# Kernel tuning notes

Measured on AMD Instinct MI355X. Metric: run time of the kernel, lower is better.

Reference implementation:

```python
import math
import jax, jax.numpy as jnp
from jax import lax

D_MODEL = 2048
BATCH = 16
SEQ = 256
DEPTH = 2
DEC_BATCH = 2
DEC_SEQ = 2048
PAST_LEN = 256

GRID_W = 64
N_MIXERS = 2
N_A_LAYERS = (DEPTH + N_MIXERS - 1) // N_MIXERS
N_B_LAYERS = DEPTH // N_MIXERS
N_SUB = 3
A_HEAD_DIM = 128
A_HEADS = D_MODEL // A_HEAD_DIM
A_KV_HEADS = 4
B_QK_DIM = 64
B_V_DIM = 2 * B_QK_DIM
B_HEADS = D_MODEL // B_V_DIM
D_FF = ((8 * D_MODEL // 3 + 127) // 128) * 128
ROPE_THETA = 10000.0
Q_BLOCK = 128
EPS = 1e-6
MACARON_WEIGHT = 0.5
DEEPNORM_ALPHA = (2 * DEPTH) ** 0.25
DEEPNORM_BETA = (8 * DEPTH) ** -0.25


def layer_norm(x, g, b):
    xf = x.astype(jnp.float32)
    mu = jnp.mean(xf, -1, keepdims=True)
    xc = xf - mu
    var = jnp.mean(xc * xc, -1, keepdims=True)
    return (xc * lax.rsqrt(var + EPS) * g + b).astype(x.dtype)


def rms_norm(x, g):
    xf = x.astype(jnp.float32)
    return (xf * lax.rsqrt(jnp.mean(xf * xf, -1, keepdims=True) + EPS) * g).astype(x.dtype)


def modulation(cond, w, b):
    m = jax.nn.silu(cond) @ w + b
    return m.reshape(cond.shape[0], N_SUB, 3, D_MODEL)


def modulate(x, m, s):
    shift = m[:, s, 0][:, None, :]
    scale = m[:, s, 1][:, None, :]
    gate = m[:, s, 2][:, None, :]
    return x * (1 + scale) + shift, gate


def post_norm(x, out, g, b):
    return layer_norm(DEEPNORM_ALPHA * x + out, g, b)


def swiglu(h, w_in, w_out):
    gu = h @ w_in
    g, u = jnp.split(gu, 2, axis=-1)
    return (jax.nn.silu(g) * u) @ w_out


def ffn_sublayer(x, m, s, w_in, w_out, g, b):
    h, gate = modulate(x, m, s)
    return post_norm(x, MACARON_WEIGHT * gate * swiglu(h, w_in, w_out), g, b)


def axial_rope(rows, dim):
    row = jnp.repeat(jnp.arange(rows, dtype=jnp.float32), GRID_W)
    col = jnp.tile(jnp.arange(GRID_W, dtype=jnp.float32), rows)
    quarter = dim // 4
    inv = ROPE_THETA ** (-jnp.arange(quarter, dtype=jnp.float32) / quarter)
    ang = jnp.concatenate([row[:, None] * inv, col[:, None] * inv], axis=-1)
    return jnp.cos(ang), jnp.sin(ang)


def apply_rope(x, cos, sin):
    shp = (cos.shape[0],) + (1,) * (x.ndim - 3) + (cos.shape[-1],)
    cos = cos.reshape(shp)
    sin = sin.reshape(shp)
    xf = x.astype(jnp.float32)
    half = x.shape[-1] // 2
    x1, x2 = xf[..., :half], xf[..., half:]
    return jnp.concatenate([x1 * cos - x2 * sin, x2 * cos + x1 * sin], axis=-1).astype(x.dtype)


def split_query_blocks(q):
    bsz, s = q.shape[0], q.shape[1]
    return q.reshape(bsz, s // Q_BLOCK, Q_BLOCK, *q.shape[2:]).swapaxes(0, 1)


def merge_query_blocks(o):
    nb, bsz, qb = o.shape[0], o.shape[1], o.shape[2]
    return o.swapaxes(0, 1).reshape(bsz, nb * qb, *o.shape[3:])


def gqa_attention(q, k, v):
    bsz, s, h, d = q.shape
    kvh = k.shape[2]
    qg = q.reshape(bsz, s, kvh, h // kvh, d)
    scale = d ** -0.5

    def block(qb):
        sc = jnp.einsum('bqhgd,bkhd->bhgqk', qb, k).astype(jnp.float32) * scale
        p = jax.nn.softmax(sc, axis=-1).astype(v.dtype)
        return jnp.einsum('bhgqk,bkhd->bqhgd', p, v)

    o = lax.map(block, split_query_blocks(qg))
    return merge_query_blocks(o).reshape(bsz, s, h * d)


def diff_attention(q, k, v, lam):
    scale = q.shape[-1] ** -0.5

    def block(qb):
        sc = jnp.einsum('bqhcd,bkhcd->cbhqk', qb, k).astype(jnp.float32) * scale
        p = jax.nn.softmax(sc, axis=-1)
        w = (p[0] - lam * p[1]).astype(v.dtype)
        return jnp.einsum('bhqk,bkhd->bqhd', w, v)

    o = lax.map(block, split_query_blocks(q))
    return merge_query_blocks(o)


def mixer_a_qkv(h, w_qkv, qn, kn):
    bsz, s, _ = h.shape
    qkv = h @ w_qkv
    q, k, v = jnp.split(qkv, [A_HEADS * A_HEAD_DIM, (A_HEADS + A_KV_HEADS) * A_HEAD_DIM], axis=-1)
    q = rms_norm(q.reshape(bsz, s, A_HEADS, A_HEAD_DIM), qn)
    k = rms_norm(k.reshape(bsz, s, A_KV_HEADS, A_HEAD_DIM), kn)
    v = v.reshape(bsz, s, A_KV_HEADS, A_HEAD_DIM)
    return q, k, v


def mixer_b_qkv(h, w_qkv):
    bsz, s, _ = h.shape
    qk_w = B_HEADS * 2 * B_QK_DIM
    q, k, v = jnp.split(h @ w_qkv, [qk_w, 2 * qk_w], axis=-1)
    q = q.reshape(bsz, s, B_HEADS, 2, B_QK_DIM)
    k = k.reshape(bsz, s, B_HEADS, 2, B_QK_DIM)
    v = v.reshape(bsz, s, B_HEADS, B_V_DIM)
    return q, k, v


def diff_lambda_init(layer_idx):
    return 0.8 - 0.6 * math.exp(-0.3 * layer_idx)


def diff_lambda(lam_p, lambda_init):
    lp = lam_p.astype(jnp.float32)
    return jnp.exp(jnp.sum(lp[0] * lp[1])) - jnp.exp(jnp.sum(lp[2] * lp[3])) + lambda_init


def diff_output(o, subln_g, lambda_init, w_o):
    bsz, s = o.shape[0], o.shape[1]
    o = rms_norm(o, subln_g) * (1.0 - lambda_init)
    return o.reshape(bsz, s, B_HEADS * B_V_DIM) @ w_o


def setup_inputs(seed: int = 0) -> dict:
    key = jax.random.key(seed)
    ks = jax.random.split(key, 24)
    f32 = jnp.float32
    nrm = lambda k, shp, sc: jax.random.normal(k, shp, f32) * sc
    qkv_a_w = (A_HEADS + 2 * A_KV_HEADS) * A_HEAD_DIM
    qkv_b_w = 2 * B_HEADS * 2 * B_QK_DIM + B_HEADS * B_V_DIM
    return {
        "x_prompt": nrm(ks[0], (BATCH, SEQ, D_MODEL), 1.0),
        "x_sample": nrm(ks[1], (DEC_BATCH, DEC_SEQ, D_MODEL), 1.0),
        "cache_a_k": nrm(ks[2], (DEC_BATCH, N_A_LAYERS, PAST_LEN, A_KV_HEADS, A_HEAD_DIM), 1.0),
        "cache_a_v": nrm(ks[3], (DEC_BATCH, N_A_LAYERS, PAST_LEN, A_KV_HEADS, A_HEAD_DIM), 1.0),
        "cache_b_k": nrm(ks[4], (DEC_BATCH, N_B_LAYERS, PAST_LEN, B_HEADS, 2, B_QK_DIM), 1.0),
        "cache_b_v": nrm(ks[5], (DEC_BATCH, N_B_LAYERS, PAST_LEN, B_HEADS, B_V_DIM), 1.0),
        "c": nrm(ks[6], (DEC_BATCH, D_MODEL), 1.0),
        "c_ctx": nrm(ks[7], (D_MODEL,), 1.0),
        "ada_w": nrm(ks[8], (DEPTH, D_MODEL, N_SUB * 3 * D_MODEL), 0.5 * D_MODEL ** -0.5),
        "ada_b": nrm(ks[9], (DEPTH, N_SUB * 3 * D_MODEL), 0.01),
        "ln_g": 1.0 + nrm(ks[10], (DEPTH, N_SUB, D_MODEL), 0.01),
        "ln_b": nrm(ks[11], (DEPTH, N_SUB, D_MODEL), 0.01),
        "ffn_w_in": nrm(ks[12], (DEPTH, 2, D_MODEL, 2 * D_FF), D_MODEL ** -0.5),
        "ffn_w_out": nrm(ks[13], (DEPTH, 2, D_FF, D_MODEL), DEEPNORM_BETA * D_FF ** -0.5),
        "a_w_qkv": nrm(ks[14], (N_A_LAYERS, D_MODEL, qkv_a_w), D_MODEL ** -0.5),
        "a_q_norm": 1.0 + nrm(ks[15], (N_A_LAYERS, A_HEAD_DIM), 0.01),
        "a_k_norm": 1.0 + nrm(ks[16], (N_A_LAYERS, A_HEAD_DIM), 0.01),
        "a_w_o": nrm(ks[17], (N_A_LAYERS, A_HEADS * A_HEAD_DIM, D_MODEL), DEEPNORM_BETA * (A_HEADS * A_HEAD_DIM) ** -0.5),
        "b_w_qkv": nrm(ks[18], (N_B_LAYERS, D_MODEL, qkv_b_w), D_MODEL ** -0.5),
        "b_lambda": nrm(ks[19], (N_B_LAYERS, 4, B_QK_DIM), 0.1),
        "b_subln": 1.0 + nrm(ks[20], (N_B_LAYERS, B_V_DIM), 0.01),
        "b_w_o": nrm(ks[21], (N_B_LAYERS, B_HEADS * B_V_DIM, D_MODEL), DEEPNORM_BETA * (B_HEADS * B_V_DIM) ** -0.5),
    }


def reference(x_prompt, x_sample, cache_a_k, cache_a_v, cache_b_k, cache_b_v, c, c_ctx,
              ada_w, ada_b, ln_g, ln_b, ffn_w_in, ffn_w_out,
              a_w_qkv, a_q_norm, a_k_norm, a_w_o,
              b_w_qkv, b_lambda, b_subln, b_w_o):
    x = x_prompt
    new_a_k, new_a_v, new_b_k, new_b_v = [], [], [], []
    for i in range(DEPTH):
        j = i // N_MIXERS
        m = modulation(c_ctx[None, :], ada_w[i], ada_b[i])
        x = ffn_sublayer(x, m, 0, ffn_w_in[i, 0], ffn_w_out[i, 0], ln_g[i, 0], ln_b[i, 0])
        h, gate = modulate(x, m, 1)
        if i % N_MIXERS == 0:
            q, k, v = mixer_a_qkv(h, a_w_qkv[j], a_q_norm[j], a_k_norm[j])
            y = gqa_attention(q, k, v) @ a_w_o[j]
            new_a_k.append(k)
            new_a_v.append(v)
        else:
            lam_init = diff_lambda_init(i)
            q, k, v = mixer_b_qkv(h, b_w_qkv[j])
            o = diff_attention(q, k, v, diff_lambda(b_lambda[j], lam_init))
            y = diff_output(o, b_subln[j], lam_init, b_w_o[j])
            new_b_k.append(k)
            new_b_v.append(v)
        x = post_norm(x, gate * y, ln_g[i, 1], ln_b[i, 1])
        x = ffn_sublayer(x, m, 2, ffn_w_in[i, 1], ffn_w_out[i, 1], ln_g[i, 2], ln_b[i, 2])
    y_prompt = x

    rows = x_sample.shape[1] // GRID_W
    cos_a, sin_a = axial_rope(rows, A_HEAD_DIM)
    cos_b, sin_b = axial_rope(rows, B_QK_DIM)
    x = x_sample
    for i in range(DEPTH):
        j = i // N_MIXERS
        m = modulation(c, ada_w[i], ada_b[i])
        x = ffn_sublayer(x, m, 0, ffn_w_in[i, 0], ffn_w_out[i, 0], ln_g[i, 0], ln_b[i, 0])
        h, gate = modulate(x, m, 1)
        if i % N_MIXERS == 0:
            q, k, v = mixer_a_qkv(h, a_w_qkv[j], a_q_norm[j], a_k_norm[j])
            q = apply_rope(q, cos_a, sin_a)
            k = apply_rope(k, cos_a, sin_a)
            k_all = jnp.concatenate([cache_a_k[:, j], k], axis=1)
            v_all = jnp.concatenate([cache_a_v[:, j], v], axis=1)
            y = gqa_attention(q, k_all, v_all) @ a_w_o[j]
        else:
            lam_init = diff_lambda_init(i)
            q, k, v = mixer_b_qkv(h, b_w_qkv[j])
            q = apply_rope(q, cos_b, sin_b)
            k = apply_rope(k, cos_b, sin_b)
            k_all = jnp.concatenate([cache_b_k[:, j], k], axis=1)
            v_all = jnp.concatenate([cache_b_v[:, j], v], axis=1)
            o = diff_attention(q, k_all, v_all, diff_lambda(b_lambda[j], lam_init))
            y = diff_output(o, b_subln[j], lam_init, b_w_o[j])
        x = post_norm(x, gate * y, ln_g[i, 1], ln_b[i, 1])
        x = ffn_sublayer(x, m, 2, ffn_w_in[i, 1], ffn_w_out[i, 1], ln_g[i, 2], ln_b[i, 2])
    y_sample = x

    new_a_k = jnp.stack(new_a_k, axis=1)
    new_a_v = jnp.stack(new_a_v, axis=1)
    new_b_k = jnp.stack(new_b_k, axis=1)
    new_b_v = jnp.stack(new_b_v, axis=1)
    return (y_prompt, y_sample, new_a_k, new_a_v, new_b_k, new_b_v)
```

## Files before the change

kernel.hip:

```cpp
#include <hip/hip_runtime.h>
#include <hip/hip_bf16.h>
#include <hip/hip_cooperative_groups.h>
#include <cstdio>
#include <cstdint>
__device__ __forceinline__ int fresh_tid() { int t = threadIdx.x; asm volatile("" : "+v"(t)); return t; }
namespace pg8 {
#define PG8_LAS __attribute__((address_space(3)))
typedef unsigned short bf16_t;
typedef short bf16x8 __attribute__((ext_vector_type(8)));
typedef float f32x4 __attribute__((ext_vector_type(4)));
typedef unsigned u32x4 __attribute__((ext_vector_type(4)));
constexpr int BM = 256, BK = 64, HALF = 128, HTB = HALF * BK * 2  , STAGE_BYTES = 8 * HTB, NXCD = 8, WGM = 8;

__host__ __device__ __forceinline__ int lds_byte(int r, int c) { const int st = (r >> 4) * 2 + (c >> 5), rr = r & 15, cc = c & 31, ob = rr * 64 + cc * 2; return st * 1024 + (ob ^ (((ob >> 9) & 1) << 5)); }
__host__ __device__ __forceinline__ void stage_rc(int b, int& R, int& C) { const int st = b / 1024, sb = b % 1024, swz = sb ^ (((sb >> 9) & 1) << 5); R = (st >> 1) * 16 + swz / 64; C = (st & 1) * 32 + (swz % 64) / 2; }
__host__ __device__ __forceinline__ int perm32(int rho) { const int n = rho >> 4, i = rho & 15; return 8 * (i >> 2) + 4 * n + (i & 3); }

struct Unit { int pm, pn; };
struct Gemm { const bf16_t* A; const bf16_t* Bt; int M, N, K; };

struct StaticOrder {
    int nM, nN, nwg, G, c;
    __host__ __device__ void init(int M, int N, int G_, int c_) { nM = M / BM; nN = N / BM; nwg = nM * nN; G = G_; c = c_; }
    __host__ __device__ bool next(int i, Unit& u) const {
// ... 372 lines not shown
constexpr float LAM_INIT = 0.35550906759f;
constexpr int LDS_BYTES = 147456;

constexpr size_t al256(size_t x) { return (x + 255) / 256 * 256; }
constexpr size_t WS_BAR = 0, BAR_BYTES = 16384;
constexpr size_t WS_MOD = BAR_BYTES;
constexpr size_t WS_WIN = al256(WS_MOD + (size_t)2 * 3 * NMOD * 4);
constexpr size_t SZ_WIN = (size_t)2 * DFF * DM * 2;
constexpr size_t WS_WOUT = WS_WIN + 4 * SZ_WIN;
constexpr size_t SZ_WOUT = (size_t)DM * DFF * 2;
constexpr size_t WS_WQA = WS_WOUT + 4 * SZ_WOUT;
constexpr size_t WS_WQB = WS_WQA + (size_t)NQKV_A * DM * 2;
constexpr size_t WS_WOA = WS_WQB + (size_t)NQKV_B * DM * 2;
constexpr size_t WS_WOB = WS_WOA + (size_t)DM * DM * 2;
constexpr size_t WS_H = WS_WOB + (size_t)DM * DM * 2;
constexpr size_t WS_ACT = WS_H + (size_t)MTOK * DM * 2;
constexpr size_t WS_QKV = WS_ACT + (size_t)MTOK * DFF * 2;
constexpr size_t WS_KA = WS_QKV + (size_t)MTOK * NQKV_B * 2;
constexpr size_t WS_VA = WS_KA + (size_t)KVROWS * 512 * 2;
constexpr size_t WS_KB = WS_VA + (size_t)KVROWS * 512 * 2;
constexpr size_t WS_VB = WS_KB + (size_t)KVROWS * 2048 * 2;
constexpr size_t WS_O = WS_VB + (size_t)KVROWS * 2048 * 2;
constexpr size_t WS_OT = WS_O + (size_t)MTOK * DM * 2;
constexpr size_t WS_END = WS_OT + (size_t)MTOK * 4096 * 4;

constexpr size_t OUT_X = 0, OUT_NAK = (size_t)MTOK * DM, OUT_NAV = OUT_NAK + (size_t)NCTX * 512, OUT_NBK = OUT_NAV + (size_t)NCTX * 512, OUT_NBV = OUT_NBK + (size_t)NCTX * 2048;

__device__ __forceinline__ float wave_sum(float v) {
#pragma unroll
    for (int o = 1; o < 64; o <<= 1) v += __shfl_xor(v, o);
    return v;
}
__device__ __forceinline__ unsigned pk_bf16(float lo, float hi) { return pg8::cvt_pk_bf16(lo, hi); }
__device__ __forceinline__ float bf2f(bf16_t b) { return __uint_as_float((unsigned)b << 16); }
__device__ __forceinline__ bf16_t f2bf(float f) { return (bf16_t)(pk_bf16(f, 0.f) & 0xffffu); }
#define LDS_WAIT() asm volatile("s_waitcnt lgkmcnt(0)" ::: "memory")

#define XB_TMO      128
#define XB_XCNT(j)  (256  + 64 * (j))
#define XB_XSUB(j)  (1280 + 64 * (j))
#define XB_XGEN(j)  (2304 + 64 * (j))
#define XB_TOP      3328
#define XB_TOPGEN   3392
#define XCD_BAR_WORDS 3456
#define XB_SPIN_CAP (1u << 18)

__device__ __forceinline__ unsigned xb_ld(unsigned* p)              { return __hip_atomic_load(p, __ATOMIC_RELAXED, __HIP_MEMORY_SCOPE_AGENT); }
__device__ __forceinline__ unsigned xb_add(unsigned* p, unsigned v) { return __hip_atomic_fetch_add(p, v, __ATOMIC_RELAXED, __HIP_MEMORY_SCOPE_AGENT); }
__device__ __forceinline__ unsigned xb_xcc_id() { return (unsigned)__builtin_amdgcn_s_getreg((3 << 11) | 20) & 0xFu; }
#define XB_SPIN(cond, bar) do { unsigned _sp = 0; while (cond) { __builtin_amdgcn_s_sleep(1); \
    if ((++_sp & 255u) == 0u) { if (xb_ld(&(bar)[XB_TMO])) break; if (_sp > XB_SPIN_CAP) { atomicAdd(&(bar)[XB_TMO], 1u); break; } } } } while (0)

struct XcdBarrier {
    unsigned* bar; unsigned x;
    volatile LAS unsigned* st;
};

__device__ __forceinline__ XcdBarrier xcd_barrier_post(unsigned* bar, volatile LAS unsigned* st) {
    XcdBarrier b; b.bar = bar; b.x = xb_xcc_id(); b.st = st;
    if (threadIdx.x == 0) (void)xb_add(&bar[XB_XCNT(b.x)], 1u);
    return b;
}
__device__ __forceinline__ void xcd_barrier_complete(unsigned* bar, unsigned x, unsigned& nloc, unsigned& nx) {
    const unsigned G = gridDim.x * gridDim.y * gridDim.z;
    unsigned sum, cnt, mine, sp = 0u;
    for (;;) {
        sum = 0u; cnt = 0u; mine = 0u;
#pragma unroll
        for (unsigned j = 0; j < 16; ++j) { const unsigned c = xb_ld(&bar[XB_XCNT(j)]); sum += c; cnt += (c > 0u) ? 1u : 0u; mine = (j == x) ? c : mine; }
        if (sum == G) break;
        __builtin_amdgcn_s_sleep(1);
        if ((++sp & 255u) == 0u) { if (xb_ld(&bar[XB_TMO])) break; if (sp > XB_SPIN_CAP) { atomicAdd(&bar[XB_TMO], 1u); break; } }
    }
    nloc = mine > 0u ? mine : 1u; nx = cnt > 0u ? cnt : 1u;
}

__device__ __forceinline__ void xcd_barrier(const XcdBarrier& b) {
    asm volatile("s_waitcnt vmcnt(0)" ::: "memory");
    __syncthreads();
    if (threadIdx.x == 0) {
        unsigned* bar = b.bar;
        __builtin_amdgcn_s_waitcnt(0);
        unsigned nloc = b.st[0], nx = b.st[1];
        if (nloc == 0u) { xcd_barrier_complete(bar, b.x, nloc, nx); b.st[0] = nloc; b.st[1] = nx; }
        const unsigned old = xb_add(&bar[XB_XSUB(b.x)], 1u);
        const unsigned gen = old / nloc;
        if (old + 1u == (gen + 1u) * nloc) {
            __builtin_amdgcn_fence(__ATOMIC_RELEASE, "agent");
            asm volatile("s_waitcnt vmcnt(0)" ::: "memory");
            const unsigned og = xb_add(&bar[XB_TOP], 1u);
            const unsigned tg = og / nx;
            if (og + 1u == (tg + 1u) * nx) xb_add(&bar[XB_TOPGEN], 1u);
            else XB_SPIN(xb_ld(&bar[XB_TOPGEN]) == tg, bar);
            __builtin_amdgcn_fence(__ATOMIC_ACQUIRE, "agent");
            xb_add(&bar[XB_XGEN(b.x)], 1u);
            asm volatile("s_waitcnt vmcnt(0)" ::: "memory");
        } else {
            XB_SPIN(xb_ld(&bar[XB_XGEN(b.x)]) == gen, bar);
            __builtin_amdgcn_fence(__ATOMIC_ACQUIRE, "agent");
            asm volatile("s_waitcnt vmcnt(0)" ::: "memory");
        }
    }
    __syncthreads();
}

struct Args { const float* in[22]; float* out; unsigned char* ws; int ph_lo, ph_hi; };

__device__ __forceinline__ void p0_gemv(const Args& a, LAS unsigned char* lds, int G) {
    const int tid = fresh_tid(), lane = tid & 63, wave = tid >> 6;
    LAS float* sc = (LAS float*)lds;
    LAS float* red = sc + 3 * DM;
    const float* c = a.in[6]; const float* cctx = a.in[7];
    for (int i = tid; i < 3 * DM; i += NTHREADS) { const int ci = i / DM, k = i % DM; const float v = ci == 0 ? cctx[k] : c[(ci - 1) * DM + k]; sc[i] = pg8::silu_f(v); }
    __syncthreads();
    float* MOD = (float*)(a.ws + WS_MOD);
    for (int item = blockIdx.x; item < 2 * 144; item += G) {
        const int l = item / 144, cgp = item % 144;
        const float* W = a.in[8] + (size_t)l * DM * NMOD + cgp * 128 + 2 * lane;
        f32x2 acc0 = {0.f, 0.f}, acc1 = {0.f, 0.f}, acc2 = {0.f, 0.f};
        const int kb = wave * 256;
        for (int k = kb; k < kb + 256; k += 8) {
            f32x2 w[8];
#pragma unroll
            for (int i = 0; i < 8; ++i) w[i] = *(const f32x2*)(W + (size_t)(k + i) * NMOD);
#pragma unroll
            for (int i = 0; i < 8; ++i) { acc0 += w[i] * sc[k + i]; acc1 += w[i] * sc[DM + k + i]; acc2 += w[i] * sc[2 * DM + k + i]; }
        }
        *(LAS f32x2*)(red + (wave * 3 + 0) * 128 + 2 * lane) = acc0;
        *(LAS f32x2*)(red + (wave * 3 + 1) * 128 + 2 * lane) = acc1;
        *(LAS f32x2*)(red + (wave * 3 + 2) * 128 + 2 * lane) = acc2;
        __syncthreads();
        if (tid < 384) { const int ci = tid >> 7, j = tid & 127; float s = 0.f;
#pragma unroll
            for (int w = 0; w < 8; ++w) s += red[(w * 3 + ci) * 128 + j];
            MOD[(size_t)(l * 3 + ci) * NMOD + cgp * 128 + j] = s + a.in[9][(size_t)l * NMOD + cgp * 128 + j]; }
        __syncthreads();
    }
}
__device__ __forceinline__ void p0_transpose_tile(const float* W, int K, int N, bf16_t* WT, int k0, int n0, int rb, LAS float* scr, int lane) {
    const int kk0 = lane >> 4, c4 = (lane & 15) * 4;
    f32x4 v[16];
#pragma unroll
    for (int i = 0; i < 16; ++i) v[i] = *(const f32x4*)(W + (size_t)(k0 + 4 * i + kk0) * N + n0 + c4);
#pragma unroll
    for (int i = 0; i < 16; ++i) { LAS float* d = scr + (4 * i + kk0) * 65 + c4; d[0] = v[i].x; d[1] = v[i].y; d[2] = v[i].z; d[3] = v[i].w; }
    LDS_WAIT();
    const int c = lane & 7;
#pragma unroll
    for (int j = 0; j < 8; ++j) { const int n = (lane >> 3) + 8 * j; const LAS float* s = scr + (8 * c) * 65 + n;
        u32x4 o; o.x = pk_bf16(s[0 * 65], s[1 * 65]); o.y = pk_bf16(s[2 * 65], s[3 * 65]); o.z = pk_bf16(s[4 * 65], s[5 * 65]); o.w = pk_bf16(s[6 * 65], s[7 * 65]);
        *(u32x4*)(WT + (size_t)(rb + n) * K + k0 + 8 * c) = o; }
    LDS_WAIT();
}
__device__ __forceinline__ void p0_convert(const Args& a, LAS unsigned char* lds, int G) {
    const int tid = fresh_tid(), lane = tid & 63, wave = tid >> 6;
    LAS float* scr = (LAS float*)lds + wave * (64 * 65);
    const int gw = blockIdx.x * NWAVES + wave, NGW = G * NWAVES;
    constexpr int I_IN = 32 * 172, I_OUT = 86 * 32, I_QA = 32 * 48, I_QB = 32 * 96, I_O = 32 * 32;
    constexpr int NITEMS = 4 * I_IN + 4 * I_OUT + I_QA + I_QB + 2 * I_O;
    for (int it = gw; it < NITEMS; it += NGW) {
        int r = it;
        if (r < 4 * I_IN) { const int w = r / I_IN; r -= w * I_IN; const int kb = r / 172, nb = r % 172, n0 = nb * 64;
            const int f = n0 < DFF ? n0 : n0 - DFF; const int rb = 256 * (f >> 7) + (f & 127) + (n0 < DFF ? 0 : 128);
            p0_transpose_tile(a.in[12] + (size_t)w * DM * 2 * DFF, DM, 2 * DFF, (bf16_t*)(a.ws + WS_WIN + w * SZ_WIN), kb * 64, n0, rb, scr, lane); continue; }
        r -= 4 * I_IN;
        if (r < 4 * I_OUT) { const int w = r / I_OUT; r -= w * I_OUT; const int kb = r / 32, nb = r % 32;
            p0_transpose_tile(a.in[13] + (size_t)w * DFF * DM, DFF, DM, (bf16_t*)(a.ws + WS_WOUT + w * SZ_WOUT), kb * 64, nb * 64, nb * 64, scr, lane); continue; }
        r -= 4 * I_OUT;
        if (r < I_QA) { const int kb = r / 48, nb = r % 48; p0_transpose_tile(a.in[14], DM, NQKV_A, (bf16_t*)(a.ws + WS_WQA), kb * 64, nb * 64, nb * 64, scr, lane); continue; }
        r -= I_QA;
        if (r < I_QB) { const int kb = r / 96, nb = r % 96; p0_transpose_tile(a.in[18], DM, NQKV_B, (bf16_t*)(a.ws + WS_WQB), kb * 64, nb * 64, nb * 64, scr, lane); continue; }
        r -= I_QB;
        if (r < I_O) { const int kb = r / 32, nb = r % 32; p0_transpose_tile(a.in[17], DM, DM, (bf16_t*)(a.ws + WS_WOA), kb * 64, nb * 64, nb * 64, scr, lane); continue; }
        r -= I_O;
        { const int kb = r / 32, nb = r % 32; p0_transpose_tile(a.in[21], DM, DM, (bf16_t*)(a.ws + WS_WOB), kb * 64, nb * 64, nb * 64, scr, lane); }
    }
    const size_t gt = (size_t)blockIdx.x * NTHREADS + tid, NGT = (size_t)G * NTHREADS;
    constexpr size_t NA8 = (size_t)2 * 256 * 512 / 8, NB8 = (size_t)2 * 256 * 2048 / 8;
    for (size_t i = gt; i < 2 * NA8 + 2 * NB8; i += NGT) {
        const float* src; bf16_t* dst; size_t j; int wdt;
        if (i < NA8) { j = i; src = a.in[2]; dst = (bf16_t*)(a.ws + WS_KA); wdt = 512; }
        else if (i < 2 * NA8) { j = i - NA8; src = a.in[3]; dst = (bf16_t*)(a.ws + WS_VA); wdt = 512; }
        else if (i < 2 * NA8 + NB8) { j = i - 2 * NA8; src = a.in[4]; dst = (bf16_t*)(a.ws + WS_KB); wdt = 2048; }
        else { j = i - 2 * NA8 - NB8; src = a.in[5]; dst = (bf16_t*)(a.ws + WS_VB); wdt = 2048; }
        const size_t e = j * 8, row = e / wdt, col = e % wdt, b = row >> 8, t = row & 255;
        const f32x4 x0 = *(const f32x4*)(src + e), x1 = *(const f32x4*)(src + e + 4);
        u32x4 o; o.x = pk_bf16(x0.x, x0.y); o.y = pk_bf16(x0.z, x0.w); o.z = pk_bf16(x1.x, x1.y); o.w = pk_bf16(x1.z, x1.w);
        *(u32x4*)(dst + (size_t)(4096 + b * 2304 + t) * wdt + col) = o;
    }
}

__device__ __forceinline__ int cidx_of(int row) { return row < NCTX ? 0 : 1 + ((row - NCTX) >> 11); }
__device__ __forceinline__ void ln_phase(const Args& a, bool first, const float* g, const float* bta, const float* modp, int G) {
    const int tid = fresh_tid(), lane = tid & 63, wave = tid >> 6;
    const int gw = blockIdx.x * NWAVES + wave, NGW = G * NWAVES;
    float* X = a.out + OUT_X; bf16_t* H = (bf16_t*)(a.ws + WS_H);
    for (int row = gw; row < MTOK; row += NGW) {
        const float* src = first ? (row < NCTX ? a.in[0] + (size_t)row * DM : a.in[1] + (size_t)(row - NCTX) * DM) : X + (size_t)row * DM;
        f32x4 v[8];
#pragma unroll
        for (int j = 0; j < 8; ++j) v[j] = *(const f32x4*)(src + 4 * lane + 256 * j);
        if (!first) {
            float s = 0.f;
#pragma unroll
            for (int j = 0; j < 8; ++j) s += (v[j].x + v[j].y) + (v[j].z + v[j].w);
            const float mean = wave_sum(s) * (1.f / DM); float s2 = 0.f;
#pragma unroll
            for (int j = 0; j < 8; ++j) { v[j] = v[j] - mean; s2 += (v[j].x * v[j].x + v[j].y * v[j].y) + (v[j].z * v[j].z + v[j].w * v[j].w); }
            const float rstd = 1.0f / sqrtf(wave_sum(s2) * (1.f / DM) + LN_EPS);
#pragma unroll
            for (int j = 0; j < 8; ++j) { const f32x4 gg = *(const f32x4*)(g + 4 * lane + 256 * j), bb = *(const f32x4*)(bta + 4 * lane + 256 * j); v[j] = v[j] * rstd * gg + bb; }
        }
#pragma unroll
        for (int j = 0; j < 8; ++j) *(f32x4*)(X + (size_t)row * DM + 4 * lane + 256 * j) = v[j];
        if (modp) {
            const float* mp = modp + (size_t)cidx_of(row) * NMOD;
#pragma unroll
            for (int j = 0; j < 8; ++j) { const f32x4 sh = *(const f32x4*)(mp + 4 * lane + 256 * j), scl = *(const f32x4*)(mp + DM + 4 * lane + 256 * j);
                const f32x4 h = v[j] * (scl + 1.0f) + sh; u32x2 o; o.x = pk_bf16(h.x, h.y); o.y = pk_bf16(h.z, h.w);
                *(u32x2*)(H + (size_t)row * DM + 4 * lane + 256 * j) = o; }
        }
    }
}
__device__ __forceinline__ void normrope_a(const Args& a, int G) {
    const int tid = fresh_tid(), lane = tid & 63, wave = tid >> 6;
    const int gw = blockIdx.x * NWAVES + wave, NGW = G * NWAVES;
    bf16_t* QKV = (bf16_t*)(a.ws + WS_QKV); bf16_t* KA = (bf16_t*)(a.ws + WS_KA); bf16_t* VA = (bf16_t*)(a.ws + WS_VA);
    const float qn0 = a.in[15][lane], qn1 = a.in[15][64 + lane], kn0 = a.in[16][lane], kn1 = a.in[16][64 + lane];
    const float inv = __builtin_amdgcn_exp2f(-13.287712379549449f * (float)(lane & 31) * (1.0f / 32.0f));
    for (int row = gw; row < MTOK; row += NGW) {
        const bool lat = row >= NCTX; const int s = (row - NCTX) & 2047, b = (row - NCTX) >> 11;
        float cs = 1.f, sn = 0.f;
        if (lat) { const float pos = (float)(lane < 32 ? (s >> 6) : (s & 63)); const float ang = pos * inv; cs = __cosf(ang); sn = __sinf(ang); }
        const int kvrow = lat ? 4096 + b * 2304 + 256 + s : row;
        bf16_t* src = QKV + (size_t)row * NQKV_A;
#pragma unroll 4
        for (int j = 0; j < 20; ++j) {
            const float x1 = bf2f(src[j * 128 + lane]), x2 = bf2f(src[j * 128 + 64 + lane]);
            const float rstd = 1.0f / sqrtf(wave_sum(x1 * x1 + x2 * x2) * (1.f / 128.f) + LN_EPS);
            const float y1 = x1 * rstd * (j < 16 ? qn0 : kn0), y2 = x2 * rstd * (j < 16 ? qn1 : kn1);
            const float o1 = y1 * cs - y2 * sn, o2 = y2 * cs + y1 * sn;
            if (j < 16) { src[j * 128 + lane] = f2bf(o1); src[j * 128 + 64 + lane] = f2bf(o2); }
            else { bf16_t* kd = KA + (size_t)kvrow * 512 + (j - 16) * 128; kd[lane] = f2bf(o1); kd[64 + lane] = f2bf(o2);
                if (!lat) { float* od = a.out + OUT_NAK + (size_t)row * 512 + (j - 16) * 128; od[lane] = o1; od[64 + lane] = o2; } }
        }
        const u32x4 vv = *(const u32x4*)(src + 2560 + lane * 8);
        *(u32x4*)(VA + (size_t)kvrow * 512 + lane * 8) = vv;
        if (!lat) { float* od = a.out + OUT_NAV + (size_t)row * 512 + lane * 8;
            f32x4 lo = {__uint_as_float(vv.x << 16), __uint_as_float(vv.x & 0xffff0000u), __uint_as_float(vv.y << 16), __uint_as_float(vv.y & 0xffff0000u)};
            f32x4 hi = {__uint_as_float(vv.z << 16), __uint_as_float(vv.z & 0xffff0000u), __uint_as_float(vv.w << 16), __uint_as_float(vv.w & 0xffff0000u)};
            *(f32x4*)od = lo; *(f32x4*)(od + 4) = hi; }
    }
}
__device__ __forceinline__ void normrope_b(const Args& a, int G) {
    const int tid = fresh_tid(), lane = tid & 63, wave = tid >> 6;
    const int gw = blockIdx.x * NWAVES + wave, NGW = G * NWAVES;
    bf16_t* QKV = (bf16_t*)(a.ws + WS_QKV); bf16_t* KB = (bf16_t*)(a.ws + WS_KB); bf16_t* VB = (bf16_t*)(a.ws + WS_VB);
    const int i32 = lane & 31, vsel = lane >> 5;
    const float inv = __builtin_amdgcn_exp2f(-13.287712379549449f * (float)(i32 & 15) * (1.0f / 16.0f));
    for (int row = gw; row < MTOK; row += NGW) {
        const bool lat = row >= NCTX; const int s = (row - NCTX) & 2047, b = (row - NCTX) >> 11;
        const int kvrow = lat ? 4096 + b * 2304 + 256 + s : row;
        bf16_t* src = QKV + (size_t)row * NQKV_B;
        if (lat) {
            const float pos = (float)(i32 < 16 ? (s >> 6) : (s & 63)); const float ang = pos * inv; const float cs = __cosf(ang), sn = __sinf(ang);
#pragma unroll 4
            for (int it = 0; it < 32; ++it) {
                const int vec = 2 * it + vsel; bf16_t* p = src + vec * 64;
                const float x1 = bf2f(p[i32]), x2 = bf2f(p[32 + i32]);
                const float o1 = x1 * cs - x2 * sn, o2 = x2 * cs + x1 * sn;
                bf16_t* d = vec < 32 ? p : KB + (size_t)kvrow * 2048 + (vec - 32) * 64;
                d[i32] = f2bf(o1); d[32 + i32] = f2bf(o2);
            }
#pragma unroll
            for (int j = 0; j < 4; ++j) *(u32x4*)(VB + (size_t)kvrow * 2048 + j * 512 + lane * 8) = *(const u32x4*)(src + 4096 + j * 512 + lane * 8);
        } else {
#pragma unroll
            for (int j = 0; j < 8; ++j) {
                const u32x4 vv = *(const u32x4*)(src + 2048 + j * 512 + lane * 8);
                bf16_t* dst = (j < 4 ? KB : VB) + (size_t)kvrow * 2048 + (j & 3) * 512 + lane * 8;
                *(u32x4*)dst = vv;
                float* od = a.out + (j < 4 ? OUT_NBK : OUT_NBV) + (size_t)row * 2048 + (j & 3) * 512 + lane * 8;
                f32x4 lo = {__uint_as_float(vv.x << 16), __uint_as_float(vv.x & 0xffff0000u), __uint_as_float(vv.y << 16), __uint_as_float(vv.y & 0xffff0000u)};
                f32x4 hi = {__uint_as_float(vv.z << 16), __uint_as_float(vv.z & 0xffff0000u), __uint_as_float(vv.w << 16), __uint_as_float(vv.w & 0xffff0000u)};
                *(f32x4*)od = lo; *(f32x4*)(od + 4) = hi;
            }
        }
    }
}
__device__ __forceinline__ void combine_b(const Args& a, int G) {
    const int tid = fresh_tid(), lane = tid & 63, wave = tid >> 6;
    const int gw = blockIdx.x * NWAVES + wave, NGW = G * NWAVES;
    const float* lp = a.in[19];
    const float lam = __expf(wave_sum(lp[lane] * lp[64 + lane])) - __expf(wave_sum(lp[128 + lane] * lp[192 + lane])) + LAM_INIT;
    const float g0 = a.in[20][lane] * (1.0f - LAM_INIT), g1 = a.in[20][64 + lane] * (1.0f - LAM_INIT);
    const float* OT = (const float*)(a.ws + WS_OT); bf16_t* O = (bf16_t*)(a.ws + WS_O);
    for (int row = gw; row < MTOK; row += NGW) {
#pragma unroll 4
        for (int h = 0; h < 16; ++h) {
            const float* p1 = OT + (size_t)row * 4096 + (2 * h) * 128; const float* p2 = p1 + 128;
            const float oa = p1[lane] - lam * p2[lane], ob = p1[64 + lane] - lam * p2[64 + lane];
            const float rstd = 1.0f / sqrtf(wave_sum(oa * oa + ob * ob) * (1.f / 128.f) + LN_EPS);
            O[(size_t)row * DM + h * 128 + lane] = f2bf(oa * rstd * g0); O[(size_t)row * DM + h * 128 + 64 + lane] = f2bf(ob * rstd * g1);
        }
    }
}
__device__ __forceinline__ void attn_a(const Args& a, char* lds, int vcu, int G) {
    const att::bf16* QKV = (const att::bf16*)(a.ws + WS_QKV); const att::bf16* KA = (const att::bf16*)(a.ws + WS_KA); const att::bf16* VA = (const att::bf16*)(a.ws + WS_VA);
    att::bf16* O = (att::bf16*)(a.ws + WS_O);
    for (int u = vcu; u < 512; u += G) {
        if (u < 256) { const int b = u >> 7, h = (u >> 3) & 15, qt = u & 7; const size_t qrow = 4096 + (size_t)b * 2048 + qt * 256, krow = 4096 + (size_t)b * 2304;
            att::attn_dense_body<128, att::bf16>(QKV + qrow * NQKV_A + h * 128, NQKV_A, KA + krow * 512 + (h >> 2) * 128, 512, VA + krow * 512 + (h >> 2) * 128, 512, O + qrow * DM + h * 128, DM, 2304, lds); }
        else { const int v = u - 256, b = v >> 4, h = v & 15; const size_t qrow = (size_t)b * 256;
            att::attn_dense_body<128, att::bf16>(QKV + qrow * NQKV_A + h * 128, NQKV_A, KA + qrow * 512 + (h >> 2) * 128, 512, VA + qrow * 512 + (h >> 2) * 128, 512, O + qrow * DM + h * 128, DM, 256, lds); }
    }
}
__device__ __forceinline__ void attn_b(const Args& a, char* lds, int vcu, int G) {
    const att::bf16* QKV = (const att::bf16*)(a.ws + WS_QKV); const att::bf16* KB = (const att::bf16*)(a.ws + WS_KB); const att::bf16* VB = (const att::bf16*)(a.ws + WS_VB);
    float* OT = (float*)(a.ws + WS_OT);
    for (int u = vcu; u < 1024; u += G) {
        if (u < 512) { const int b = u >> 8, hp = (u >> 3) & 31, qt = u & 7; const size_t qrow = 4096 + (size_t)b * 2048 + qt * 256, krow = 4096 + (size_t)b * 2304;
            att::attn_dense_body<64, float>(QKV + qrow * NQKV_B + hp * 64, NQKV_B, KB + krow * 2048 + hp * 64, 2048, VB + krow * 2048 + (hp >> 1) * 128, 2048, OT + qrow * 4096 + hp * 128, 4096, 2304, lds); }
        else { const int v = u - 512, b = v >> 5, hp = v & 31; const size_t qrow = (size_t)b * 256;
            att::attn_dense_body<64, float>(QKV + qrow * NQKV_B + hp * 64, NQKV_B, KB + qrow * 2048 + hp * 64, 2048, VB + qrow * 2048 + (hp >> 1) * 128, 2048, OT + qrow * 4096 + hp * 128, 4096, 256, lds); }
    }
}

__global__ void __launch_bounds__(NTHREADS, 2) mega_fwd(Args a) {
    extern __shared__ __attribute__((aligned(16))) unsigned char lds_raw[];
    LAS unsigned char* lds = (LAS unsigned char*)lds_raw;
    cg::grid_group grid = cg::this_grid();
    const int G = gridDim.x, bx = blockIdx.x;
    const int vcu = (G % 8 == 0) ? (bx % 8) * (G / 8) + bx / 8 : bx;
    const float* MOD = (const float*)(a.ws + WS_MOD);
    volatile LAS unsigned* misc = (volatile LAS unsigned*)(lds + LDS_BYTES - 64);
    if (threadIdx.x < 16) misc[threadIdx.x] = 0u;
    __syncthreads();
    const XcdBarrier bar = xcd_barrier_post((unsigned*)(a.ws + WS_BAR), misc);
    if (a.ph_hi < 0) grid.sync();
    int ph = 0;
#define RUNN(n, ...) do { if (ph >= a.ph_lo && ph < a.ph_hi) { for (int rep_ = 0; rep_ < (n); ++rep_) { const bool PROBE_DRY = rep_ + 1 < (n); (void)PROBE_DRY; __VA_ARGS__; \
        if (ph + 1 < a.ph_hi) { xcd_barrier(bar); if (PROBE & 2) xcd_barrier(bar); } } } ++ph; } while (0)
#define RUN(...) RUNN(1, __VA_ARGS__)

    RUNN((PROBE & 1) ? 2 : 1, { p0_gemv(a, lds, G); p0_convert(a, lds, G); });
    RUN(ln_phase(a, true, nullptr, nullptr, MOD, G));
    for (int l = 0; l < 2; ++l) {
        for (int s = 0; s < 3; ++s) {
            const float* modl = MOD + (size_t)l * 3 * NMOD;
            if (s != 1) {
                const int w = l * 2 + (s >> 1);
                RUNN((PROBE & 4) ? 2 : 1, { pg8::Gemm g{(const bf16_t*)(a.ws + WS_H), (const bf16_t*)(a.ws + WS_WIN + w * SZ_WIN), MTOK, 2 * DFF, DM};
                      pg8::StaticOrder S; S.init(MTOK, 2 * DFF, G, bx);
                      pg8::EpiSwiglu E{(bf16_t*)(a.ws + WS_ACT), DFF};
                      pg8::gemm_phase<pg8::EpiSwiglu, pg8::StaticOrder, true, true>(lds, g, S, E); });
                RUNN((PROBE & 16) ? 2 : 1, { pg8::Gemm g{(const bf16_t*)(a.ws + WS_ACT), (const bf16_t*)(a.ws + WS_WOUT + w * SZ_WOUT), MTOK, DM, DFF};
                      pg8::StaticOrder S; S.init(MTOK, DM, G, bx);
                      pg8::EpiRes E{a.out + OUT_X, PROBE_DRY ? (float*)(a.ws + WS_OT) : a.out + OUT_X, modl + s * 3 * DM + 2 * DM, NMOD, ALPHA, 0.5f};
                      pg8::gemm_phase<pg8::EpiRes, pg8::StaticOrder, true, true>(lds, g, S, E); });
            } else {
                const int nq = l == 0 ? NQKV_A : NQKV_B;
                RUNN((PROBE & 32) ? 2 : 1, { pg8::Gemm g{(const bf16_t*)(a.ws + WS_H), (const bf16_t*)(a.ws + (l == 0 ? WS_WQA : WS_WQB)), MTOK, nq, DM};
                      pg8::StaticOrder S; S.init(MTOK, nq, G, bx);
                      pg8::EpiPlain E{(bf16_t*)(a.ws + WS_QKV), nq};
                      pg8::gemm_phase<pg8::EpiPlain, pg8::StaticOrder, true, true>(lds, g, S, E); });
                if (l == 0) {
                    RUN(normrope_a(a, G));
                    RUNN((PROBE & 8) ? 2 : 1, attn_a(a, (char*)lds_raw, vcu, G));
                } else {
                    RUN(normrope_b(a, G));
                    RUNN((PROBE & 8) ? 2 : 1, attn_b(a, (char*)lds_raw, vcu, G));
                    RUN(combine_b(a, G));
                }
                RUN({ pg8::Gemm g{(const bf16_t*)(a.ws + WS_O), (const bf16_t*)(a.ws + (l == 0 ? WS_WOA : WS_WOB)), MTOK, DM, DM};
                      pg8::StaticOrder S; S.init(MTOK, DM, G, bx);
                      pg8::EpiRes E{a.out + OUT_X, a.out + OUT_X, modl + s * 3 * DM + 2 * DM, NMOD, ALPHA, 1.0f};
                      pg8::gemm_phase<pg8::EpiRes, pg8::StaticOrder, true, true>(lds, g, S, E); });
            }
            const float* nmod = s < 2 ? modl + (s + 1) * 3 * DM : (l == 0 ? MOD + (size_t)3 * NMOD : nullptr);
            RUN(ln_phase(a, false, a.in[10] + (size_t)(l * 3 + s) * DM, a.in[11] + (size_t)(l * 3 + s) * DM, nmod, G));
        }
    }
#undef RUN
#undef RUNN
}
constexpr int N_PHASES = 2 + 3 + 3 + 4 + 3 + 3 + 5 + 3 + 1;

#ifndef MK_MULTI
#define MK_MULTI 0
#endif
extern "C" void kernel_launch(void* const* d_in, const int* in_sizes, int n_in, void* d_out, int out_size, void* d_ws, size_t ws_size, hipStream_t stream) {
    static int grid = 0;
    if (grid == 0) {
        if (n_in != 22 || ws_size < WS_END || out_size != (int)(OUT_NBV + (size_t)NCTX * 2048)) { fprintf(stderr, "kernel_launch: unexpected shapes (n_in %d, out %d, ws %zu need %zu)\n", n_in, out_size, ws_size, (size_t)WS_END); grid = -1; return; }
        int dev = 0, cus = 0, per_cu = 0;
        hipGetDevice(&dev); hipDeviceGetAttribute(&cus, hipDeviceAttributeMultiprocessorCount, dev);
        if (hipFuncSetAttribute((const void*)mega_fwd, hipFuncAttributeMaxDynamicSharedMemorySize, LDS_BYTES) != hipSuccess) { fprintf(stderr, "kernel_launch: hipFuncSetAttribute failed\n"); grid = -1; return; }
        if (hipOccupancyMaxActiveBlocksPerMultiprocessor(&per_cu, (const void*)mega_fwd, NTHREADS, LDS_BYTES) != hipSuccess || per_cu < 1) { fprintf(stderr, "kernel_launch: occupancy query gives %d\n", per_cu); per_cu = 1; }
        (void)hipGetLastError();
        grid = cus * 1;
    }
    if (grid < 0) return;
    if (hipMemsetAsync((char*)d_ws + WS_BAR, 0, BAR_BYTES, stream) != hipSuccess) { fprintf(stderr, "kernel_launch: memset failed\n"); return; }
    Args a{};
    for (int i = 0; i < 22; ++i) a.in[i] = (const float*)d_in[i];
    a.out = (float*)d_out; a.ws = (unsigned char*)d_ws;
#if MK_MULTI
    for (int p = 0; p < 25; ++p) { a.ph_lo = p; a.ph_hi = p + 1; hipLaunchKernelGGL(mega_fwd, dim3(grid), dim3(NTHREADS), LDS_BYTES, stream, a); }
#else
    a.ph_lo = 0; a.ph_hi = 1000;
    void* args[] = {&a};
    hipError_t e = hipLaunchCooperativeKernel((const void*)mega_fwd, dim3(grid), dim3(NTHREADS), args, LDS_BYTES, stream);
    if (e != hipSuccess) fprintf(stderr, "kernel_launch: cooperative launch failed: %s (grid %d)\n", hipGetErrorString(e), grid);
#endif
}
```

Baseline: 3.341 ms.

## Defer weight transposes into SwiGLU GEMM phases on idle workgroups

Instead of converting and transposing all weight matrices up front in phase 0, only the first FFN input weight is converted there, skewed onto blocks past the first 32 (which presumably handle the GEMV). The remaining weight conversions (FFN out, QKV, O projections, later FFN inputs) run after each SwiGLU GEMM on the workgroups that have no tile in that GEMM's last partial wave. The aim is to hide conversion cost behind GEMM tail imbalance and shorten the startup phase. The risk is that conversion work lands on the critical path of later phases, and that each weight must be ready before the phase that reads it.

```diff
diff --git a/kernel.hip b/kernel.hip
--- a/kernel.hip
+++ b/kernel.hip
@@ -548,29 +548,36 @@
         *(u32x4*)(WT + (size_t)(rb + n) * K + k0 + 8 * c) = o; }
     LDS_WAIT();
 }
-__device__ __forceinline__ void p0_convert(const Args& a, LAS unsigned char* lds, int G) {
+constexpr int I_IN = 32 * 172, I_OUT = 86 * 32, I_QA = 32 * 48, I_QB = 32 * 96, I_O = 32 * 32;
+constexpr int IT_IN0 = 0, IT_OUT0 = 4 * I_IN, IT_QA = IT_OUT0 + 4 * I_OUT, IT_QB = IT_QA + I_QA, IT_OA = IT_QB + I_QB, IT_OB = IT_OA + I_O, IT_END = IT_OB + I_O;
+__device__ __forceinline__ void p0_convert_item(const Args& a, int it, LAS float* scr, int lane) {
+    int r = it;
+    if (r < 4 * I_IN) { const int w = r / I_IN; r -= w * I_IN; const int kb = r / 172, nb = r % 172, n0 = nb * 64;
+        const int f = n0 < DFF ? n0 : n0 - DFF; const int rb = 256 * (f >> 7) + (f & 127) + (n0 < DFF ? 0 : 128);
+        p0_transpose_tile(a.in[12] + (size_t)w * DM * 2 * DFF, DM, 2 * DFF, (bf16_t*)(a.ws + WS_WIN + w * SZ_WIN), kb * 64, n0, rb, scr, lane); return; }
+    r -= 4 * I_IN;
+    if (r < 4 * I_OUT) { const int w = r / I_OUT; r -= w * I_OUT; const int kb = r / 32, nb = r % 32;
+        p0_transpose_tile(a.in[13] + (size_t)w * DFF * DM, DFF, DM, (bf16_t*)(a.ws + WS_WOUT + w * SZ_WOUT), kb * 64, nb * 64, nb * 64, scr, lane); return; }
+    r -= 4 * I_OUT;
+    if (r < I_QA) { const int kb = r / 48, nb = r % 48; p0_transpose_tile(a.in[14], DM, NQKV_A, (bf16_t*)(a.ws + WS_WQA), kb * 64, nb * 64, nb * 64, scr, lane); return; }
+    r -= I_QA;
+    if (r < I_QB) { const int kb = r / 96, nb = r % 96; p0_transpose_tile(a.in[18], DM, NQKV_B, (bf16_t*)(a.ws + WS_WQB), kb * 64, nb * 64, nb * 64, scr, lane); return; }
+    r -= I_QB;
+    if (r < I_O) { const int kb = r / 32, nb = r % 32; p0_transpose_tile(a.in[17], DM, DM, (bf16_t*)(a.ws + WS_WOA), kb * 64, nb * 64, nb * 64, scr, lane); return; }
+    r -= I_O;
+    { const int kb = r / 32, nb = r % 32; p0_transpose_tile(a.in[21], DM, DM, (bf16_t*)(a.ws + WS_WOB), kb * 64, nb * 64, nb * 64, scr, lane); }
+}
+__device__ __forceinline__ void p0_convert_ranges(const Args& a, LAS unsigned char* lds, int worker, int nworkers, int lo0, int n0, int lo1, int n1, int lo2, int n2, int lo3, int n3) {
     const int tid = fresh_tid(), lane = tid & 63, wave = tid >> 6;
     LAS float* scr = (LAS float*)lds + wave * (64 * 65);
-    const int gw = blockIdx.x * NWAVES + wave, NGW = G * NWAVES;
-    constexpr int I_IN = 32 * 172, I_OUT = 86 * 32, I_QA = 32 * 48, I_QB = 32 * 96, I_O = 32 * 32;
-    constexpr int NITEMS = 4 * I_IN + 4 * I_OUT + I_QA + I_QB + 2 * I_O;
-    for (int it = gw; it < NITEMS; it += NGW) {
-        int r = it;
-        if (r < 4 * I_IN) { const int w = r / I_IN; r -= w * I_IN; const int kb = r / 172, nb = r % 172, n0 = nb * 64;
-            const int f = n0 < DFF ? n0 : n0 - DFF; const int rb = 256 * (f >> 7) + (f & 127) + (n0 < DFF ? 0 : 128);
-            p0_transpose_tile(a.in[12] + (size_t)w * DM * 2 * DFF, DM, 2 * DFF, (bf16_t*)(a.ws + WS_WIN + w * SZ_WIN), kb * 64, n0, rb, scr, lane); continue; }
-        r -= 4 * I_IN;
-        if (r < 4 * I_OUT) { const int w = r / I_OUT; r -= w * I_OUT; const int kb = r / 32, nb = r % 32;
-            p0_transpose_tile(a.in[13] + (size_t)w * DFF * DM, DFF, DM, (bf16_t*)(a.ws + WS_WOUT + w * SZ_WOUT), kb * 64, nb * 64, nb * 64, scr, lane); continue; }
-        r -= 4 * I_OUT;
-        if (r < I_QA) { const int kb = r / 48, nb = r % 48; p0_transpose_tile(a.in[14], DM, NQKV_A, (bf16_t*)(a.ws + WS_WQA), kb * 64, nb * 64, nb * 64, scr, lane); continue; }
-        r -= I_QA;
-        if (r < I_QB) { const int kb = r / 96, nb = r % 96; p0_transpose_tile(a.in[18], DM, NQKV_B, (bf16_t*)(a.ws + WS_WQB), kb * 64, nb * 64, nb * 64, scr, lane); continue; }
-        r -= I_QB;
-        if (r < I_O) { const int kb = r / 32, nb = r % 32; p0_transpose_tile(a.in[17], DM, DM, (bf16_t*)(a.ws + WS_WOA), kb * 64, nb * 64, nb * 64, scr, lane); continue; }
-        r -= I_O;
-        { const int kb = r / 32, nb = r % 32; p0_transpose_tile(a.in[21], DM, DM, (bf16_t*)(a.ws + WS_WOB), kb * 64, nb * 64, nb * 64, scr, lane); }
-    }
+    const int total = n0 + n1 + n2 + n3;
+    for (int v = worker * NWAVES + wave; v < total; v += nworkers * NWAVES) {
+        const int it = v < n0 ? lo0 + v : (v < n0 + n1 ? lo1 + (v - n0) : (v < n0 + n1 + n2 ? lo2 + (v - n0 - n1) : lo3 + (v - n0 - n1 - n2)));
+        p0_convert_item(a, it, scr, lane);
+    }
+}
+__device__ __forceinline__ void p0_caches(const Args& a, int G) {
+    const int tid = fresh_tid();
     const size_t gt = (size_t)blockIdx.x * NTHREADS + tid, NGT = (size_t)G * NTHREADS;
     constexpr size_t NA8 = (size_t)2 * 256 * 512 / 8, NB8 = (size_t)2 * 256 * 2048 / 8;
     for (size_t i = gt; i < 2 * NA8 + 2 * NB8; i += NGT) {
@@ -739,8 +746,8 @@
         if (ph + 1 < a.ph_hi) { xcd_barrier(bar); if (PROBE & 2) xcd_barrier(bar); } } } ++ph; } while (0)
 #define RUN(...) RUNN(1, __VA_ARGS__)
 
-    RUNN((PROBE & 1) ? 2 : 1, { p0_gemv(a, lds, G); p0_convert(a, lds, G); });
-    RUN(ln_phase(a, true, nullptr, nullptr, MOD, G));
+    RUNN((PROBE & 1) ? 2 : 1, { p0_gemv(a, lds, G); { const bool skew = G > 64; const int wk = skew ? bx - 32 : bx; if (wk >= 0) p0_convert_ranges(a, lds, wk, skew ? G - 32 : G, IT_IN0, I_IN, 0, 0, 0, 0, 0, 0); } p0_caches(a, G); });
+    RUNN((PROBE & 64) ? 2 : 1, ln_phase(a, true, nullptr, nullptr, MOD, G));
     for (int l = 0; l < 2; ++l) {
         for (int s = 0; s < 3; ++s) {
             const float* modl = MOD + (size_t)l * 3 * NMOD;
@@ -749,7 +756,13 @@
                 RUNN((PROBE & 4) ? 2 : 1, { pg8::Gemm g{(const bf16_t*)(a.ws + WS_H), (const bf16_t*)(a.ws + WS_WIN + w * SZ_WIN), MTOK, 2 * DFF, DM};
                       pg8::StaticOrder S; S.init(MTOK, 2 * DFF, G, bx);
                       pg8::EpiSwiglu E{(bf16_t*)(a.ws + WS_ACT), DFF};
-                      pg8::gemm_phase<pg8::EpiSwiglu, pg8::StaticOrder, true, true>(lds, g, S, E); });
+                      pg8::gemm_phase<pg8::EpiSwiglu, pg8::StaticOrder, true, true>(lds, g, S, E);
+                      if (!PROBE_DRY) { const int rem = (32 * 43) % G; const int wk = rem == 0 ? bx : bx - rem, nwk = rem == 0 ? G : G - rem;
+                        if (wk >= 0) {
+                          if (w == 0) p0_convert_ranges(a, lds, wk, nwk, IT_OUT0, I_OUT, IT_QA, I_QA, IT_OA, I_O, IT_IN0 + I_IN, I_IN);
+                          else if (w == 1) p0_convert_ranges(a, lds, wk, nwk, IT_OUT0 + I_OUT, I_OUT, IT_IN0 + 2 * I_IN, I_IN, IT_QB, I_QB, 0, 0);
+                          else if (w == 2) p0_convert_ranges(a, lds, wk, nwk, IT_OUT0 + 2 * I_OUT, I_OUT, IT_OB, I_O, IT_IN0 + 3 * I_IN, I_IN, 0, 0);
+                          else p0_convert_ranges(a, lds, wk, nwk, IT_OUT0 + 3 * I_OUT, I_OUT, 0, 0, 0, 0, 0, 0); } } });
                 RUNN((PROBE & 16) ? 2 : 1, { pg8::Gemm g{(const bf16_t*)(a.ws + WS_ACT), (const bf16_t*)(a.ws + WS_WOUT + w * SZ_WOUT), MTOK, DM, DFF};
                       pg8::StaticOrder S; S.init(MTOK, DM, G, bx);
                       pg8::EpiRes E{a.out + OUT_X, PROBE_DRY ? (float*)(a.ws + WS_OT) : a.out + OUT_X, modl + s * 3 * DM + 2 * DM, NMOD, ALPHA, 0.5f};
@@ -766,7 +779,7 @@
                 } else {
                     RUN(normrope_b(a, G));
                     RUNN((PROBE & 8) ? 2 : 1, attn_b(a, (char*)lds_raw, vcu, G));
-                    RUN(combine_b(a, G));
+                    RUNN((PROBE & 128) ? 2 : 1, combine_b(a, G));
                 }
                 RUN({ pg8::Gemm g{(const bf16_t*)(a.ws + WS_O), (const bf16_t*)(a.ws + (l == 0 ? WS_WOA : WS_WOB)), MTOK, DM, DM};
                       pg8::StaticOrder S; S.init(MTOK, DM, G, bx);
```

Measured after the change: 3.265 ms. -2.3%, faster.
